# Kernel optimization log

Hardware: AMD Instinct MI355X
Metric: run time of the kernel (lower is better)

Reference implementation:

```python
import math
import jax, jax.numpy as jnp
from jax import lax

D_MODEL = 1024
BATCH = 4
SEQ = 8192
DEPTH = 4

S5_CHANNELS = D_MODEL // 2
S5_GROUP = 16
S5_GROUPS = S5_CHANNELS // S5_GROUP
S5_STATE = 64
DT_MIN = 1e-3
DT_MAX = 1e-1
DIL_WIDTH = D_MODEL // 2
DIL_HEAD_DIM = 64
DIL_HEADS = DIL_WIDTH // DIL_HEAD_DIM
DIL_PATTERNS = ((128, 1), (512, 4), (2048, 16))
BAND_BLOCK = 128
DIFF_HEAD_DIM = 64
DIFF_HEADS = D_MODEL // (2 * DIFF_HEAD_DIM)
DIFF_WIDTH = DIFF_HEADS * 2 * DIFF_HEAD_DIM
QUERY_BLOCK = 128
NUM_BUCKETS = 32
MAX_DISTANCE = 2048
BIAS_HEADS = DIL_HEADS + DIFF_HEADS
D_FF = -(-(8 * D_MODEL) // (3 * 256)) * 256
N_EVEN = (DEPTH + 1) // 2
N_ODD = DEPTH // 2
EVEN_IN = S5_CHANNELS + 3 * DIL_WIDTH
EVEN_OUT = S5_CHANNELS + DIL_WIDTH
EPS = 1e-6
NEG_INF = -1e30


def rms_norm(x, g):
    xf = x.astype(jnp.float32)
    inv = lax.rsqrt(jnp.mean(xf * xf, axis=-1, keepdims=True) + EPS)
    return (xf * inv).astype(x.dtype) * g


def rel_bucket(dist):
    max_exact = NUM_BUCKETS // 2
    d = jnp.maximum(dist, 0)
    scaled = (jnp.log(jnp.maximum(d, 1).astype(jnp.float32) / max_exact)
              / math.log(MAX_DISTANCE / max_exact) * (NUM_BUCKETS - max_exact))
    large = jnp.minimum(max_exact + scaled.astype(jnp.int32), NUM_BUCKETS - 1)
    return jnp.where(d < max_exact, d, large)


def swiglu(h, w_gate, w_up, w_down):
    return (jax.nn.silu(h @ w_gate) * (h @ w_up)) @ w_down


def s5_mixer(u, lam_re, lam_im, log_dt, b_re, b_im, c_re, c_im, d_skip, glu_w, glu_b):
    f32 = jnp.float32
    bn, s, _ = u.shape
    uf = u.astype(f32).reshape(bn, s, S5_GROUPS, S5_GROUP)
    lr = lam_re.astype(f32)
    li = lam_im.astype(f32)
    dt = jnp.exp(log_dt.astype(f32))[:, None]
    mag = jnp.exp(lr * dt)
    ar = mag * jnp.cos(li * dt)
    ai = mag * jnp.sin(li * dt)
    nr, ni = ar - 1.0, ai
    den = lr * lr + li * li
    cr = ((nr * lr + ni * li) / den)[..., None]
    ci = ((ni * lr - nr * li) / den)[..., None]
    br, bi = b_re.astype(f32), b_im.astype(f32)
    bbar_r = cr * br - ci * bi
    bbar_i = cr * bi + ci * br
    xr = jnp.einsum('bsgc,gpc->bsgp', uf, bbar_r)
    xi = jnp.einsum('bsgc,gpc->bsgp', uf, bbar_i)
    a_r = jnp.broadcast_to(ar, (1, s, S5_GROUPS, S5_STATE))
    a_i = jnp.broadcast_to(ai, (1, s, S5_GROUPS, S5_STATE))

    def combine(left, right):
        a1r, a1i, b1r, b1i = left
        a2r, a2i, b2r, b2i = right
        return (a2r * a1r - a2i * a1i,
                a2r * a1i + a2i * a1r,
                a2r * b1r - a2i * b1i + b2r,
                a2r * b1i + a2i * b1r + b2i)

    _, _, hr, hi = lax.associative_scan(combine, (a_r, a_i, xr, xi), axis=1)
    y = (jnp.einsum('bsgp,gcp->bsgc', hr, c_re.astype(f32))
         - jnp.einsum('bsgp,gcp->bsgc', hi, c_im.astype(f32)))
    y = y + d_skip.astype(f32).reshape(S5_GROUPS, S5_GROUP) * uf
    y = jax.nn.gelu(y.reshape(bn, s, S5_CHANNELS))
    y = y * jax.nn.sigmoid(y @ glu_w.astype(f32) + glu_b.astype(f32))
    return y.astype(u.dtype)


def dilated_branch(q, k, v, table, window, dilation):
    f32 = jnp.float32
    bn, s, h, hd = q.shape
    length = s // dilation
    n_blk = -(-length // BAND_BLOCK)
    lp = n_blk * BAND_BLOCK
    span = window // dilation

    def to_blocks(t):
        t = t.reshape(bn, length, dilation, h, -1).transpose(0, 2, 1, 3, 4)
        t = jnp.pad(t, ((0, 0), (0, 0), (0, lp - length), (0, 0), (0, 0)))
        return t.reshape(bn, dilation, n_blk, BAND_BLOCK, h, t.shape[-1])

    def with_prev(t):
        prev = jnp.pad(t, ((0, 0), (0, 0), (1, 0), (0, 0), (0, 0), (0, 0)))[:, :, :-1]
        return jnp.concatenate([prev, t], axis=3)

    qb = to_blocks(q)
    kb = with_prev(to_blocks(k))
    vb = with_prev(to_blocks(v))
    logits = jnp.einsum('brnqhe,brnkhe->brnhqk', qb, kb).astype(f32) * (hd ** -0.5)
    qi = jnp.arange(BAND_BLOCK)[:, None]
    kc = jnp.arange(2 * BAND_BLOCK)[None, :]
    steps = BAND_BLOCK + qi - kc
    in_band = (steps >= 0) & (steps <= span)
    exists = (jnp.arange(n_blk)[:, None, None] > 0) | (kc >= BAND_BLOCK)[None]
    mask = in_band[None] & exists
    bucket = rel_bucket(jnp.clip(steps, 0, span) * dilation)
    bias = jnp.transpose(table[bucket], (2, 0, 1)).astype(f32)
    logits = jnp.where(mask[None, None, :, None], logits + bias, NEG_INF)
    m = jnp.max(logits, axis=-1, keepdims=True)
    p = jnp.exp(logits - m)
    den = jnp.sum(p, axis=-1, keepdims=True)
    o = jnp.einsum('brnhqk,brnkhe->brnqhe', (p / den).astype(v.dtype), vb)
    lse = jnp.swapaxes((m + jnp.log(den))[..., 0], -1, -2)

    def from_blocks(t):
        t = t.reshape(bn, dilation, lp, h, -1)[:, :, :length]
        return t.transpose(0, 2, 1, 3, 4).reshape(bn, s, h, -1)

    return from_blocks(o.astype(f32)), from_blocks(lse[..., None])[..., 0]


def dilated_attention(q, k, v, table):
    outs, lses = [], []
    for window, dilation in DIL_PATTERNS:
        o, lse = dilated_branch(q, k, v, table, window, dilation)
        outs.append(o)
        lses.append(lse)
    alpha = jax.nn.softmax(jnp.stack(lses), axis=0)
    o = jnp.sum(alpha[..., None] * jnp.stack(outs), axis=0)
    return o.astype(q.dtype)


def diff_attention(q1, q2, k1, k2, v, table, lam):
    f32 = jnp.float32
    bn, s, h, hd = q1.shape
    n_blk = s // QUERY_BLOCK
    scale = hd ** -0.5
    kpos = jnp.arange(s)

    def to_blocks(t):
        return jnp.moveaxis(t.reshape(bn, n_blk, QUERY_BLOCK, h, hd), 1, 0)

    def one_block(args):
        q1b, q2b, start = args
        dist = (start + jnp.arange(QUERY_BLOCK))[:, None] - kpos[None, :]
        causal = dist >= 0
        bias = jnp.transpose(table[rel_bucket(dist)], (2, 0, 1)).astype(f32)

        def probs(qb, kk):
            lg = jnp.einsum('bqhe,bkhe->bhqk', qb, kk).astype(f32) * scale + bias
            return jax.nn.softmax(jnp.where(causal, lg, NEG_INF), axis=-1)

        a = probs(q1b, k1) - lam * probs(q2b, k2)
        return jnp.einsum('bhqk,bkhe->bqhe', a.astype(v.dtype), v)

    starts = jnp.arange(n_blk) * QUERY_BLOCK
    out = lax.map(one_block, (to_blocks(q1), to_blocks(q2), starts))
    return jnp.moveaxis(out, 0, 1).reshape(bn, s, h, 2 * hd)


def setup_inputs(seed: int = 0) -> dict:
    key = jax.random.key(seed)
    ks = jax.random.split(key, 32)
    f32 = jnp.float32
    nrm = lambda k, shape, scale: jax.random.normal(k, shape, f32) * scale
    n_idx = jnp.arange(S5_STATE, dtype=f32)
    return {
        "x": jax.random.normal(ks[0], (BATCH, SEQ, D_MODEL), f32),
        "rel_bias": nrm(ks[1], (NUM_BUCKETS, BIAS_HEADS), 0.2),
        "norm_mix": 1.0 + nrm(ks[2], (DEPTH, D_MODEL), 0.02),
        "norm_ffn": 1.0 + nrm(ks[3], (DEPTH, D_MODEL), 0.02),
        "norm_final": 1.0 + nrm(ks[4], (D_MODEL,), 0.02),
        "ffn_w_gate": nrm(ks[5], (DEPTH, D_MODEL, D_FF), D_MODEL ** -0.5),
        "ffn_w_up": nrm(ks[6], (DEPTH, D_MODEL, D_FF), D_MODEL ** -0.5),
        "ffn_w_down": nrm(ks[7], (DEPTH, D_FF, D_MODEL), D_FF ** -0.5),
        "even_w_in": nrm(ks[8], (N_EVEN, D_MODEL, EVEN_IN), D_MODEL ** -0.5),
        "even_w_out": nrm(ks[9], (N_EVEN, EVEN_OUT, D_MODEL), EVEN_OUT ** -0.5),
        "s5_lambda_re": -0.5 + nrm(ks[10], (N_EVEN, S5_GROUPS, S5_STATE), 0.01),
        "s5_lambda_im": math.pi * n_idx + nrm(ks[11], (N_EVEN, S5_GROUPS, S5_STATE), 0.01),
        "s5_log_dt": jax.random.uniform(ks[12], (N_EVEN, S5_GROUPS), f32,
                                        math.log(DT_MIN), math.log(DT_MAX)),
        "s5_b_re": nrm(ks[13], (N_EVEN, S5_GROUPS, S5_STATE, S5_GROUP), (2 * S5_GROUP) ** -0.5),
        "s5_b_im": nrm(ks[14], (N_EVEN, S5_GROUPS, S5_STATE, S5_GROUP), (2 * S5_GROUP) ** -0.5),
        "s5_c_re": nrm(ks[15], (N_EVEN, S5_GROUPS, S5_GROUP, S5_STATE), (2 * S5_STATE) ** -0.5),
        "s5_c_im": nrm(ks[16], (N_EVEN, S5_GROUPS, S5_GROUP, S5_STATE), (2 * S5_STATE) ** -0.5),
        "s5_d": nrm(ks[17], (N_EVEN, S5_CHANNELS), 1.0),
        "s5_glu_w": nrm(ks[18], (N_EVEN, S5_CHANNELS, S5_CHANNELS), S5_CHANNELS ** -0.5),
        "s5_glu_b": nrm(ks[19], (N_EVEN, S5_CHANNELS), 0.02),
        "odd_w_in": nrm(ks[20], (N_ODD, D_MODEL, 3 * DIFF_WIDTH), D_MODEL ** -0.5),
        "odd_w_out": nrm(ks[21], (N_ODD, DIFF_WIDTH, D_MODEL), DIFF_WIDTH ** -0.5),
        "diff_lambda_q1": nrm(ks[22], (N_ODD, DIFF_HEAD_DIM), 0.1),
        "diff_lambda_k1": nrm(ks[23], (N_ODD, DIFF_HEAD_DIM), 0.1),
        "diff_lambda_q2": nrm(ks[24], (N_ODD, DIFF_HEAD_DIM), 0.1),
        "diff_lambda_k2": nrm(ks[25], (N_ODD, DIFF_HEAD_DIM), 0.1),
        "diff_subln": 1.0 + nrm(ks[26], (N_ODD, 2 * DIFF_HEAD_DIM), 0.02),
    }


def reference(x, rel_bias, norm_mix, norm_ffn, norm_final, ffn_w_gate, ffn_w_up, ffn_w_down,
              even_w_in, even_w_out, s5_lambda_re, s5_lambda_im, s5_log_dt, s5_b_re, s5_b_im,
              s5_c_re, s5_c_im, s5_d, s5_glu_w, s5_glu_b, odd_w_in, odd_w_out,
              diff_lambda_q1, diff_lambda_k1, diff_lambda_q2, diff_lambda_k2, diff_subln):
    bn, s, _ = x.shape
    table_dil = rel_bias[:, :DIL_HEADS]
    table_diff = rel_bias[:, DIL_HEADS:]
    for layer in range(DEPTH):
        h = rms_norm(x, norm_mix[layer])
        if layer % 2 == 0:
            e = layer // 2
            z = h @ even_w_in[e]
            u = z[..., :S5_CHANNELS]
            q, k, v = jnp.split(z[..., S5_CHANNELS:], 3, axis=-1)
            y_a = s5_mixer(u, s5_lambda_re[e], s5_lambda_im[e], s5_log_dt[e], s5_b_re[e],
                           s5_b_im[e], s5_c_re[e], s5_c_im[e], s5_d[e], s5_glu_w[e], s5_glu_b[e])
            hs = (bn, s, DIL_HEADS, DIL_HEAD_DIM)
            y_b = dilated_attention(q.reshape(hs), k.reshape(hs), v.reshape(hs), table_dil)
            mixed = jnp.concatenate([y_a, y_b.reshape(bn, s, DIL_WIDTH)], axis=-1)
            x = x + mixed @ even_w_out[e]
        else:
            o = layer // 2
            lam_init = 0.8 - 0.6 * math.exp(-0.3 * layer)
            z = h @ odd_w_in[o]
            q, k, v = jnp.split(z, 3, axis=-1)
            q = q.reshape(bn, s, DIFF_HEADS, 2, DIFF_HEAD_DIM)
            k = k.reshape(bn, s, DIFF_HEADS, 2, DIFF_HEAD_DIM)
            v = v.reshape(bn, s, DIFF_HEADS, 2 * DIFF_HEAD_DIM)
            lam = (jnp.exp(jnp.sum(diff_lambda_q1[o].astype(jnp.float32) * diff_lambda_k1[o].astype(jnp.float32)))
                   - jnp.exp(jnp.sum(diff_lambda_q2[o].astype(jnp.float32) * diff_lambda_k2[o].astype(jnp.float32)))
                   + lam_init)
            att = diff_attention(q[..., 0, :], q[..., 1, :], k[..., 0, :], k[..., 1, :], v,
                                 table_diff, lam)
            att = rms_norm(att, diff_subln[o]) * (1.0 - lam_init)
            x = x + att.reshape(bn, s, DIFF_WIDTH) @ odd_w_out[o]
        x = x + swiglu(rms_norm(x, norm_ffn[layer]), ffn_w_gate[layer], ffn_w_up[layer],
                       ffn_w_down[layer])
    return rms_norm(x, norm_final)
```

## Files before the change

kernel.hip:

```cpp
#include <hip/hip_runtime.h>
#include <hip/hip_cooperative_groups.h>
#include <cstdio>
#include <cstdint>
namespace cg = cooperative_groups;

#define LAS __attribute__((address_space(3)))
typedef unsigned short bf16_t;
typedef short bf16x8 __attribute__((ext_vector_type(8)));
typedef short s16x4 __attribute__((ext_vector_type(4)));
typedef float f32x4 __attribute__((ext_vector_type(4)));
typedef float f32x16 __attribute__((ext_vector_type(16)));
typedef unsigned u32x4 __attribute__((ext_vector_type(4)));
typedef unsigned u32x2 __attribute__((ext_vector_type(2)));

namespace pg8 {
constexpr int BM = 256, BK = 64, HALF = 128, HTB = HALF * BK * 2, STAGE_BYTES = 8 * HTB, NXCD = 8, WGM = 8;
__host__ __device__ __forceinline__ int lds_byte(int r, int c) { const int st = (r >> 4) * 2 + (c >> 5), rr = r & 15, cc = c & 31, ob = rr * 64 + cc * 2; return st * 1024 + (ob ^ (((ob >> 9) & 1) << 5)); }
__host__ __device__ __forceinline__ void stage_rc(int b, int& R, int& C) { const int st = b / 1024, sb = b % 1024, swz = sb ^ (((sb >> 9) & 1) << 5); R = (st >> 1) * 16 + swz / 64; C = (st & 1) * 32 + (swz % 64) / 2; }
__host__ __device__ __forceinline__ int perm32(int rho) { const int n = rho >> 4, i = rho & 15; return 8 * (i >> 2) + 4 * n + (i & 3); }

struct Unit { int pm, pn; };
struct Gemm { const bf16_t* A; const bf16_t* Bt; int lda, ldb, K; };

struct StaticOrder {
    int nM, nN, nwg, G, c;
    __host__ __device__ void init(int M, int N, int G_, int c_) { nM = M / BM; nN = N / BM; nwg = nM * nN; G = G_; c = c_; }
    __host__ __device__ bool next(int i, Unit& u) const {
        const long L = (long)i * G + c; if (L >= nwg) return false;
        int wgid = (int)L; { const int q = nwg / NXCD, r = nwg % NXCD, xcd = wgid % NXCD, off = wgid / NXCD; wgid = (xcd < r ? xcd * (q + 1) : r * (q + 1) + (xcd - r) * q) + off; }
        const int nig = WGM * nN, gid = wgid / nig, fm = gid * WGM, gsz = (nM - fm) < WGM ? (nM - fm) : WGM;
        u.pm = fm + ((wgid % nig) % gsz); u.pn = (wgid % nig) / gsz; return true;
    }
    __device__ __forceinline__ void a_ready(const Unit&) const {}
    __device__ __forceinline__ void done(const Unit&) const {}
};
struct GroupOrder {
    int total, G, c, mi, nj;
    __device__ bool next(int i, Unit& u) const {
        const int L = i * G + c; if (L >= total) return false;
        const int per = mi * nj, g = L / per, r = L % per; u.pm = g * mi + r % mi; u.pn = g * nj + r / mi; return true;
    }
    __device__ __forceinline__ void a_ready(const Unit&) const {}
    __device__ __forceinline__ void done(const Unit&) const {}
};

__device__ __forceinline__ unsigned cvt_pk_bf16(float lo, float hi) { unsigned r; asm volatile("v_cvt_pk_bf16_f32 %0, %1, %2" : "=v"(r) : "v"(lo), "v"(hi)); return r; }

template <class Epi, class Sched>
__device__ __forceinline__ void gemm_phase(LAS unsigned char* lds, const Gemm g, const Sched& S, const Epi& E) {
    int tid_ = threadIdx.x; asm volatile("" : "+v"(tid_));
    const int tid = tid_, wid = __builtin_amdgcn_readfirstlane(tid >> 6), lane = tid & 63, wr = wid >> 2, wc = wid & 3, fr = lane & 15, fq = lane >> 4;
    const int K = g.K, nt = K / BK;
    unsigned voffA[2], voffB[2];
#pragma unroll
    for (int i = 0; i < 2; ++i) { int R, C; stage_rc(tid * 16 + i * 8192, R, C); const int Rb = Epi::PERM ? ((R & ~31) + perm32(R & 31)) : R;
        voffA[i] = (unsigned)(R * g.lda + C) * 2u; voffB[i] = (unsigned)(Rb * g.ldb + C) * 2u; }
    const size_t kstep = (size_t)(BK * 2);
    const size_t hstepA = (size_t)HALF * g.lda * 2, hstepB = (size_t)HALF * g.ldb * 2;
    const size_t tstepA = 2 * hstepA, tstepB = 2 * hstepB;
    const unsigned ldsw = (unsigned)wid * 1024u;
    const int aoff = lds_byte(wr * 64 + fr, fq * 8), boff = lds_byte(wc * 32 + fr, fq * 8);
#define PG8_SA(b, h) (((b) * 2 + (h)) * HTB)
#define PG8_SB(b, h) ((4 + (b) * 2 + (h)) * HTB)
#define PG8_STAGE(bufoff, gbase, voff) do { _Pragma("unroll") for (int _i = 0; _i < 2; ++_i) \
        __builtin_amdgcn_global_load_lds((const unsigned*)((const char*)(gbase) + (voff)[_i]), (LAS unsigned*)(lds + (bufoff) + ldsw + _i * 8192), 16, 0, 0); } while (0)
#define PG8_LDA(dst, b, h) do { _Pragma("unroll") for (int m = 0; m < 4; ++m) _Pragma("unroll") for (int k = 0; k < 2; ++k) dst[m][k] = *(const LAS bf16x8*)(lds + PG8_SA(b, h) + aoff + m * 2048 + k * 1024); } while (0)
#define PG8_LDB(dst, b, h) do { _Pragma("unroll") for (int n = 0; n < 2; ++n) _Pragma("unroll") for (int k = 0; k < 2; ++k) dst[n][k] = *(const LAS bf16x8*)(lds + PG8_SB(b, h) + boff + n * 2048 + k * 1024); } while (0)
#define PG8_MMA(ai, bj, At, Bt) do { __builtin_amdgcn_s_setprio(1); _Pragma("unroll") for (int m = 0; m < 4; ++m) _Pragma("unroll") for (int n = 0; n < 2; ++n) _Pragma("unroll") for (int k = 0; k < 2; ++k) \
        acc[ai][bj][m][n] = __builtin_amdgcn_mfma_f32_16x16x32_bf16(Bt[n][k], At[m][k], acc[ai][bj][m][n], 0, 0, 0); __builtin_amdgcn_s_setprio(0); } while (0)
#define PG8_WAIT_V(n) asm volatile("s_waitcnt vmcnt(" #n ")" ::: "memory")
#define PG8_WAIT_L(n) asm volatile("s_waitcnt lgkmcnt(" #n ")" ::: "memory")
#define PG8_BAR __builtin_amdgcn_s_barrier()
#define PG8_SCHED __builtin_amdgcn_sched_barrier(0)
    Unit cur, nxt; int ui = 0;
    if (!S.next(0, cur)) return;
    f32x4 acc[2][2][4][2];
#pragma unroll
    for (int a = 0; a < 2; ++a)
#pragma unroll
        for (int b = 0; b < 2; ++b)
#pragma unroll
            for (int m = 0; m < 4; ++m)
#pragma unroll
                for (int n = 0; n < 2; ++n) acc[a][b][m][n] = (f32x4){0.f, 0.f, 0.f, 0.f};
    bf16x8 At[4][2], B0[2][2], B1[2][2];
    const char* cA = (const char*)g.A + (size_t)cur.pm * tstepA; const char* cB = (const char*)g.Bt + (size_t)cur.pn * tstepB;
    S.a_ready(cur);
    PG8_STAGE(PG8_SB(0, 0), cB, voffB); PG8_STAGE(PG8_SB(0, 1), cB + hstepB, voffB); PG8_STAGE(PG8_SA(0, 0), cA, voffA); PG8_STAGE(PG8_SA(0, 1), cA + hstepA, voffA);
    if (wr == 1) PG8_BAR;
    PG8_WAIT_V(2); PG8_BAR;
    PG8_STAGE(PG8_SB(1, 0), cB + kstep, voffB); PG8_STAGE(PG8_SA(1, 0), cA + kstep, voffA); PG8_STAGE(PG8_SB(1, 1), cB + hstepB + kstep, voffB);
    PG8_WAIT_V(6); PG8_BAR;
    for (;;) {
        const bool has_next = S.next(ui + 1, nxt);
        const char* nA = has_next ? (const char*)g.A + (size_t)nxt.pm * tstepA : cA; const char* nB = has_next ? (const char*)g.Bt + (size_t)nxt.pn * tstepB : cB;
        for (int t = 0; t < nt; t += 2) {
            const bool last = (t == nt - 2);
            const char* a1 = cA + (size_t)(t + 1) * kstep;
            const char* a2 = last ? nA : cA + (size_t)(t + 2) * kstep; const char* b2 = last ? nB : cB + (size_t)(t + 2) * kstep;
            const char* a3 = a2 + kstep; const char* b3 = b2 + kstep;
            if (last && has_next) S.a_ready(nxt);
            PG8_LDB(B0, 0, 0); PG8_LDB(B1, 0, 1); PG8_SCHED; PG8_LDA(At, 0, 0); PG8_STAGE(PG8_SA(1, 1), a1 + hstepA, voffA);
            PG8_WAIT_V(8); PG8_WAIT_L(0); PG8_BAR; PG8_MMA(0, 0, At, B0); PG8_MMA(0, 1, At, B1); PG8_BAR; PG8_SCHED;
            PG8_LDA(At, 0, 1); PG8_STAGE(PG8_SB(0, 0), b2, voffB); PG8_STAGE(PG8_SB(0, 1), b2 + hstepB, voffB); PG8_STAGE(PG8_SA(0, 0), a2, voffA);
            PG8_WAIT_V(8); PG8_WAIT_L(0); PG8_BAR; PG8_MMA(1, 0, At, B0); PG8_MMA(1, 1, At, B1); PG8_BAR; PG8_SCHED;
            PG8_LDB(B0, 1, 0); PG8_LDB(B1, 1, 1); PG8_SCHED; PG8_LDA(At, 1, 0); PG8_STAGE(PG8_SA(0, 1), a2 + hstepA, voffA);
            PG8_WAIT_V(8); PG8_WAIT_L(0); PG8_BAR; PG8_MMA(0, 0, At, B0); PG8_MMA(0, 1, At, B1); PG8_BAR; PG8_SCHED;
            PG8_LDA(At, 1, 1); PG8_STAGE(PG8_SB(1, 0), b3, voffB); PG8_STAGE(PG8_SB(1, 1), b3 + hstepB, voffB); PG8_STAGE(PG8_SA(1, 0), a3, voffA);
            PG8_WAIT_V(8); PG8_WAIT_L(0); PG8_BAR; PG8_MMA(1, 0, At, B0); PG8_MMA(1, 1, At, B1); PG8_BAR; PG8_SCHED;
        }
        if (wr == 0) PG8_BAR;
        E(acc, cur, wr, wc, fr, fq); S.done(cur);
        if (!has_next) break;
#pragma unroll
        for (int a = 0; a < 2; ++a)
#pragma unroll
            for (int b = 0; b < 2; ++b)
#pragma unroll
                for (int m = 0; m < 4; ++m)
#pragma unroll
                    for (int n = 0; n < 2; ++n) acc[a][b][m][n] = (f32x4){0.f, 0.f, 0.f, 0.f};
        cur = nxt; cA = nA; cB = nB; ++ui;
        if (wr == 1) PG8_BAR;
    }
    PG8_WAIT_V(0);
    PG8_BAR;
#undef PG8_SA
#undef PG8_SB
#undef PG8_STAGE
#undef PG8_LDA
#undef PG8_LDB
#undef PG8_MMA
#undef PG8_WAIT_V
#undef PG8_WAIT_L
#undef PG8_BAR
#undef PG8_SCHED
}
}
using pg8::cvt_pk_bf16;

constexpr int NB = 4, SEQ = 8192, DM = 1024, NT = NB * SEQ, DFF = 2816;
constexpr int CH = 32, NCHUNK = NT / CH, CPB = SEQ / CH;
constexpr int UGP = 640;
constexpr float EPS = 1e-6f, LOG2E = 1.4426950408889634f, QSC = 0.125f * 1.4426950408889634f;

constexpr size_t al256(size_t x) { return (x + 255) & ~(size_t)255; }
constexpr size_t SZ_GU = (size_t)5632 * 1024 * 2, SZ_DN = (size_t)1024 * 2816 * 2, SZ_EIN = (size_t)2048 * 1024 * 2, SZ_SQ = (size_t)1024 * 1024 * 2,
                 SZ_GLU = (size_t)512 * 512 * 2, SZ_OIN = (size_t)3072 * 1024 * 2, SZ_BTY = (size_t)32 * 512 * 640 * 2, SZ_BTF = (size_t)32 * 256 * 512 * 2;
constexpr size_t WS_GU = 0, WS_DN = WS_GU + 4 * SZ_GU, WS_EIN = WS_DN + 4 * SZ_DN, WS_EOUT = WS_EIN + 2 * SZ_EIN, WS_GLU = WS_EOUT + 2 * SZ_SQ,
                 WS_OIN = WS_GLU + 2 * SZ_GLU, WS_OOUT = WS_OIN + 2 * SZ_OIN, WS_BTY = WS_OOUT + 2 * SZ_SQ, WS_BTF = WS_BTY + 2 * SZ_BTY,
                 WS_AL = WS_BTF + 2 * SZ_BTF, WS_LUTD = WS_AL + 32768, WS_MISC = WS_LUTD + 69632, WS_BAR = WS_MISC + 16384, WS_SS = WS_BAR + 16384,
                 WS_MIXED = WS_SS + (size_t)NT * 16 * 4, WS_Z = WS_MIXED + (size_t)NT * 1024 * 2,
                 WS_XB = WS_Z + (size_t)NT * 3072 * 2, WS_END = WS_XB + (size_t)3 * NT * 512 * 2 + (size_t)3 * NT * 8 * 4;
// ... 84 lines not shown
            float s = 0.f;
#pragma unroll
            for (int bj = 0; bj < 2; ++bj) {
                float v[8];
#pragma unroll
                for (int e = 0; e < 4; ++e) {
                    if (FP32BASE) { v[e] = acc[ai][bj][m][0][e] + b[r8 % 3][bj * 2][e]; v[4 + e] = acc[ai][bj][m][1][e] + b[r8 % 3][bj * 2 + 1][e]; }
                    else {
                        const unsigned hw = hv[r8 % 3][bj][e], lw = RES_LO ? lv[r8 % 3][bj][e] : 0u;
                        const float x0 = __uint_as_float(hw << 16) + __uint_as_float(lw << 16), x1 = __uint_as_float(hw & 0xffff0000u) + __uint_as_float(lw & 0xffff0000u);
                        const int e0 = 2 * e, e1 = 2 * e + 1;
                        v[e0] = (e0 < 4 ? acc[ai][bj][m][0][e0 & 3] : acc[ai][bj][m][1][e0 & 3]) + x0;
                        v[e1] = (e1 < 4 ? acc[ai][bj][m][0][e1 & 3] : acc[ai][bj][m][1][e1 & 3]) + x1;
                    }
                }
                u32x4 wh, wl;
#pragma unroll
                for (int k = 0; k < 4; ++k) {
                    const unsigned h2 = cvt_pk_bf16(v[2 * k], v[2 * k + 1]);
                    wh[k] = h2;
                    wl[k] = cvt_pk_bf16(v[2 * k] - __uint_as_float(h2 << 16), v[2 * k + 1] - __uint_as_float(h2 & 0xffff0000u));
                    s += v[2 * k] * v[2 * k] + v[2 * k + 1] * v[2 * k + 1];
                }
                *(u32x4*)(hi + (size_t)row * 1024 + colb + bj * 128) = wh;
                if (RES_LO) *(u32x4*)(lo_row(outbase, row) + colb + bj * 128) = wl;
            }
            s += __shfl_xor(s, 16); s += __shfl_xor(s, 32);
            if (fq == 0) ss[(size_t)row * 16 + u.pn * 4 + wc] = s;
        }
#undef ER_LD
    }
};
struct EpiSwiGLU {
    static constexpr bool PERM = true;
    const float* ss; bf16_t* act;
    __device__ __forceinline__ void operator()(const f32x4 (&acc)[2][2][4][2], const Unit& u, int wr, int wc, int fr, int fq) const {
        float rsv[2][4]; rows_rs(ss, u.pm * 256 + wr * 64, fr, fq, rsv);
#pragma unroll
        for (int ai = 0; ai < 2; ++ai)
#pragma unroll
            for (int m = 0; m < 4; ++m) {
                const int row = u.pm * 256 + ai * 128 + wr * 64 + m * 16 + fr;
                const float rs = rsv[ai][m];
                const int col = u.pn * 128 + wc * 32 + 8 * fq;
                float r[8];
#pragma unroll
                for (int n = 0; n < 2; ++n)
#pragma unroll
                    for (int e = 0; e < 4; ++e) {
                        const float g = acc[ai][0][m][n][e] * rs, up = acc[ai][1][m][n][e] * rs;
                        r[n * 4 + e] = g * up * __builtin_amdgcn_rcpf(1.0f + __expf(-g));
                    }
                u32x4 w; w.x = cvt_pk_bf16(r[0], r[1]); w.y = cvt_pk_bf16(r[2], r[3]); w.z = cvt_pk_bf16(r[4], r[5]); w.w = cvt_pk_bf16(r[6], r[7]);
                *(u32x4*)(act + (size_t)row * DFF + col) = w;
            }
    }
};
struct EpiS5State {
    static constexpr bool PERM = false;
    float* sst;
    __device__ __forceinline__ void operator()(const f32x4 (&acc)[2][2][4][2], const Unit& u, int wr, int wc, int fr, int fq) const {
#pragma unroll
        for (int ai = 0; ai < 2; ++ai)
#pragma unroll
            for (int m = 0; m < 4; ++m) {
                const int row = u.pm * 256 + ai * 128 + wr * 64 + m * 16 + fr;
#pragma unroll
                for (int n = 0; n < 2; ++n) {
                    const int col = wc * 32 + n * 16 + 4 * fq;
                    *(f32x4*)(sst + (size_t)row * 128 + col) = acc[ai][0][m][n];
                }
            }
    }
};
__device__ __forceinline__ float gelu_tanh(float x) {
    const float t = 1.5957691216057308f * (x + 0.044715f * x * x * x);
    return x * __builtin_amdgcn_rcpf(1.0f + __expf(-t));
}
struct EpiS5Y {
    static constexpr bool PERM = true;
    bf16_t* yg;
    __device__ __forceinline__ void operator()(const f32x4 (&acc)[2][2][4][2], const Unit& u, int wr, int wc, int fr, int fq) const {
        const int g = u.pm >> 2;
#pragma unroll
        for (int ai = 0; ai < 2; ++ai)
#pragma unroll
            for (int m = 0; m < 4; ++m) {
                const int chunk = (u.pm & 3) * 256 + ai * 128 + wr * 64 + m * 16 + fr;
#pragma unroll
                for (int bj = 0; bj < 2; ++bj) {
                    const int col = (u.pn & 1) * 256 + bj * 128 + wc * 32 + 8 * fq;
                    const int tok = chunk * CH + (col >> 4);
                    const f32x4 a = acc[ai][bj][m][0], b = acc[ai][bj][m][1];
                    u32x4 w; w.x = cvt_pk_bf16(gelu_tanh(a[0]), gelu_tanh(a[1])); w.y = cvt_pk_bf16(gelu_tanh(a[2]), gelu_tanh(a[3]));
                    w.z = cvt_pk_bf16(gelu_tanh(b[0]), gelu_tanh(b[1])); w.w = cvt_pk_bf16(gelu_tanh(b[2]), gelu_tanh(b[3]));
                    *(u32x4*)(yg + (size_t)tok * 512 + g * 16 + (col & 15)) = w;
                }
            }
    }
};
struct EpiGLU {
    static constexpr bool PERM = true;
    const bf16_t* yg; const float* bias; bf16_t* mixed;
    __device__ __forceinline__ void operator()(const f32x4 (&acc)[2][2][4][2], const Unit& u, int wr, int wc, int fr, int fq) const {
        const int rowb = u.pm * 256 + wr * 64 + fr, colb = u.pn * 256 + wc * 32 + 8 * fq;
        f32x4 bb[2][2];
#pragma unroll
// ... 226 lines not shown
    unsigned char* ws = A.ws;
    constexpr int T_GU = (1024 / 128) * (2816 / 128), T_DN = T_GU, T_EIN = 8 * 16, T_SQ = 64, T_GLU = 16, T_OIN = 8 * 24;
    constexpr int N_TR = 4 * (2 * T_GU + T_DN) + 2 * (T_EIN + T_SQ + T_GLU + T_OIN + T_SQ);
    constexpr int N_XB = NT / 8;
    for (int it = c; it < 65; it += G) {
        if (it < 64) { s5_prep_unit(A, it >> 5, it & 31, lds); continue; }
        float* lut = (float*)(ws + WS_LUTD);
        for (int i = tid; i < 8 * 2176; i += 512) { const int h = i / 2176, d = i % 2176 - 128; lut[i] = d < 0 ? -1e30f : A.in[1][rel_bucket(d) * 16 + 8 + h] * LOG2E; }
        {
            float* m = (float*)(ws + WS_MISC);
            m[256 + tid] = A.in[1][tid];
            m[1024 + tid] = A.in[4][tid]; m[1536 + tid] = A.in[4][512 + tid];
            m[2048 + tid] = A.in[19][tid]; m[2560 + tid] = A.in[19][512 + tid];
            if (tid < 256) m[3072 + tid] = A.in[26][tid];
        }
        if (wid < 2) {
            const int o = wid;
            float a = A.in[22][o * 64 + lane] * A.in[23][o * 64 + lane], b = A.in[24][o * 64 + lane] * A.in[25][o * 64 + lane];
            a = wave_sum(a); b = wave_sum(b);
            const float lam_init = 0.8f - 0.6f * expf(-0.3f * (float)(2 * o + 1));
            if (lane == 0) { float* m = (float*)(ws + WS_MISC); m[o * 2] = expf(a) - expf(b) + lam_init; m[o * 2 + 1] = 1.0f - lam_init; }
        }
    }
    __syncthreads();
    {
        LAS float* t = (LAS float*)lds;
        if (G == 256) { if (c >= 65) for (int it = c - 65; it < N_TR; it += G - 65) { TrDesc d0; tr_decode(A, it, d0); tr_tile(d0, tid, t); } }
        else for (int it = c; it < N_TR; it += G) { TrDesc d0; tr_decode(A, it, d0); tr_tile(d0, tid, t); }
    }
    for (int it = (G == 256 ? (c >= 65 ? c - 65 : N_XB) : c); it < N_XB; it += (G == 256 ? G - 65 : G)) {
        const int row = it * 8 + wid;
        const float* xr = A.in[0] + (size_t)row * 1024;
        bf16_t* xo = (bf16_t*)(ws + WS_XB) + (size_t)row * 1024;
        float s = 0.f;
#pragma unroll
        for (int i = 0; i < 4; ++i) {
            const f32x4 v = *(const f32x4*)(xr + i * 256 + lane * 4);
            s += (v[0] * v[0] + v[1] * v[1]) + (v[2] * v[2] + v[3] * v[3]);
            u32x2 w; w.x = cvt_pk_bf16(v[0], v[1]); w.y = cvt_pk_bf16(v[2], v[3]);
            *(u32x2*)(xo + i * 256 + lane * 4) = w;
        }
        s = wave_sum(s);
        if (lane < 16) ((float*)(ws + WS_SS))[(size_t)row * 16 + lane] = lane == 0 ? s : 0.f;
    }
}

constexpr int DA_KP = 144, DA_VP = 320, DA_K2 = 64 * DA_KP, DA_KST = 2 * DA_K2, DA_VST = 64 * DA_VP, DA_VOFF = 2 * DA_KST, DA_LUT = DA_VOFF + 3 * DA_VST, DA_Q = DA_LUT + 8704;
static_assert(DA_Q + 32768 <= LDS_BARW && 128 * 132 * 4 <= DA_LUT, "diff attention LDS map");
constexpr float DA_THR = 6.0f;
__device__ __forceinline__ s16x4 tr_read(LAS const unsigned char* p) {
    typedef short v4i16_t __attribute__((ext_vector_type(4)));
    return __builtin_bit_cast(s16x4, __builtin_amdgcn_ds_read_tr16_b64_v4i16((LAS v4i16_t*)p));
}
__device__ __forceinline__ void da_kload(bf16x8 (&kf)[8], LAS const unsigned char* kb) {
#pragma unroll
    for (int d = 0; d < 4; ++d) { kf[2 * d] = *(LAS const bf16x8*)(kb + d * 32); kf[2 * d + 1] = *(LAS const bf16x8*)(kb + 32 * DA_KP + d * 32); }
}
__device__ __forceinline__ void da_qk(f32x16& s0, f32x16& s1, const bf16x8 (&kf)[8], LAS const unsigned char* qb, LAS const float* lut, int qpos, int qrow0, int kt, int hh) {
    const int dmin = qrow0 - (kt * 64 + 63);
    if (dmin >= 1513) {
#pragma unroll
        for (int r = 0; r < 16; ++r) { s0[r] = 0.f; s1[r] = 0.f; }
    } else {
        LAS const float* lp = lut + (128 - 59 + qpos - kt * 64 - 4 * hh);
#pragma unroll
        for (int r = 0; r < 16; ++r) { const int cr = (r & 3) + 8 * (r >> 2); s0[r] = lp[59 - cr]; s1[r] = lp[27 - cr]; }
    }
#pragma unroll
    for (int d = 0; d < 4; ++d) {
        const bf16x8 q = *(LAS const bf16x8*)(qb + d * 1024);
        s0 = __builtin_amdgcn_mfma_f32_32x32x16_bf16(kf[2 * d], q, s0, 0, 0, 0);
        s1 = __builtin_amdgcn_mfma_f32_32x32x16_bf16(kf[2 * d + 1], q, s1, 0, 0, 0);
    }
}
__device__ __forceinline__ void da_pv(f32x16 (&oacc)[4], LAS const unsigned char* vb, const bf16x8 (&pf)[4]) {
#pragma unroll
    for (int sk = 0; sk < 4; ++sk) {
#pragma unroll
        for (int dv = 0; dv < 4; ++dv) {
            const s16x4 lo = tr_read(vb + (16 * sk) * DA_VP + dv * 64), hi = tr_read(vb + (16 * sk + 8) * DA_VP + dv * 64);
            const bf16x8 vf = (bf16x8){lo[0], lo[1], lo[2], lo[3], hi[0], hi[1], hi[2], hi[3]};
            oacc[dv] = __builtin_amdgcn_mfma_f32_32x32x16_bf16(vf, pf[sk], oacc[dv], 0, 0, 0);
        }
        __builtin_amdgcn_sched_barrier(0);
    }
}
__device__ __forceinline__ float max3f(float a, float b, float c) { return fmaxf(fmaxf(a, b), c); }
__device__ __forceinline__ void da_smax(f32x16& s0, f32x16& s1, LAS const float* lut, float bfar, int qpos, int qrow0, int kt, int hh,
                                        float& mref, float& lrun, f32x16 (&oacc)[4], bf16x8 (&pfp)[4], float& moff) {
    const float badd = (qrow0 - (kt * 64 + 63) >= 1513) ? bfar : 0.f;
    float ma = max3f(s0[0], s0[1], s0[2]), mb = max3f(s1[0], s1[1], s1[2]);
    ma = max3f(ma, s0[3], s0[4]); mb = max3f(mb, s1[3], s1[4]);
    ma = max3f(ma, s0[5], s0[6]); mb = max3f(mb, s1[5], s1[6]);
    ma = max3f(ma, s0[7], s0[8]); mb = max3f(mb, s1[7], s1[8]);
    ma = max3f(ma, s0[9], s0[10]); mb = max3f(mb, s1[9], s1[10]);
    ma = max3f(ma, s0[11], s0[12]); mb = max3f(mb, s1[11], s1[12]);
    ma = max3f(ma, s0[13], s0[14]); mb = max3f(mb, s1[13], s1[14]);
    float mx = max3f(ma, mb, fmaxf(s0[15], s1[15]));
    mx = fmaxf(mx, __shfl_xor(mx, 32)) + badd;
    if (__builtin_amdgcn_ballot_w64(mx > mref + DA_THR) != 0ull) {
        const float mnew = fmaxf(mref, mx), alpha = __builtin_amdgcn_exp2f(mref - mnew);
        mref = mnew; lrun *= alpha;
#pragma unroll
        for (int i = 0; i < 4; ++i)
#pragma unroll
            for (int r = 0; r < 16; ++r) oacc[i][r] *= alpha;
#pragma unroll
        for (int i = 0; i < 4; ++i) {
            u32x4 w = __builtin_bit_cast(u32x4, pfp[i]);
#pragma unroll
            for (int k = 0; k < 4; ++k) w[k] = cvt_pk_bf16(__uint_as_float(w[k] << 16) * alpha, __uint_as_float(w[k] & 0xffff0000u) * alpha);
            pfp[i] = __builtin_bit_cast(bf16x8, w);
        }
    }
    moff = mref - badd;
}
__device__ __forceinline__ void da_exp(f32x16& s0, f32x16& s1, float moff, float& lrun) {
    float pa = 0.f, pb = 0.f;
#pragma unroll
    for (int r = 0; r < 16; ++r) { s0[r] = __builtin_amdgcn_exp2f(s0[r] - moff); s1[r] = __builtin_amdgcn_exp2f(s1[r] - moff); pa += s0[r]; pb += s1[r]; }
    lrun += pa + pb;
}
__device__ __forceinline__ void da_pack(const f32x16& s0, const f32x16& s1, bf16x8 (&pf)[4]) {
#pragma unroll
    for (int k2 = 0; k2 < 2; ++k2) {
// ... 42 lines not shown
    const float lam = ((const float*)(A.ws + WS_MISC))[o * 2], oscale = ((const float*)(A.ws + WS_MISC))[o * 2 + 1];
    const float* subg = (const float*)(A.ws + WS_MISC) + 3072 + o * 128;
    LAS float* lut = (LAS float*)(lds + DA_LUT);
    LAS float* exch = (LAS float*)lds;
    constexpr int NUNITS = NB * 8 * 64;
    for (int ui = c; ui < NUNITS; ui += G) {
        int tid_u = tid_; asm volatile("" : "+v"(tid_u));
        const int tid = tid_u, lane = tid & 63, qi = lane & 31, hh = lane >> 5;
        const int round = ui / 256, cc = ui % 256;
        int qb, bh;
        if (G == 256) {
            const int x = cc & 7, j = cc >> 3; bh = (round >> 1) * 8 + x; qb = (round & 1) ? j : 63 - j; }
        else { qb = 63 - (ui >> 5); bh = ui & 31; }
        const int b = bh >> 3, h = bh & 7;
        const int nt = 2 * (qb + 1);
        const size_t tok0 = (size_t)b * SEQ;
        for (int i = tid; i < 544; i += 512) *(LAS f32x4*)(lut + i * 4) = *(const f32x4*)(lutg + h * 2176 + i * 4);
        LAS unsigned char* qfl = lds + DA_Q + wid * 4096 + lane * 16;
        {
            const bf16_t* qp = z + (tok0 + qb * 128 + qt * 32 + qi) * 3072 + h * 128 + st * 64 + hh * 8;
#pragma unroll
            for (int d = 0; d < 4; ++d) *(LAS bf16x8*)(qfl + d * 1024) = *(const bf16x8*)(qp + d * 16);
        }
        const int kr = tid >> 3, kc = tid & 7;
        const bf16_t* kp1 = z + (tok0 + kr) * 3072 + 1024 + h * 128 + kc * 8;
        const int vr0 = tid >> 4, vc = tid & 15;
        const bf16_t* vp = z + (tok0 + vr0) * 3072 + 2048 + h * 128 + vc * 8;
        const unsigned kwo = kr * DA_KP + kc * 16, vwo = vr0 * DA_VP + vc * 16;
        constexpr size_t TS = (size_t)64 * 3072;
        u32x4 rk1, rk2, rv0, rv1, bk1, bk2, bv0, bv1;
#define DA_LDK(t) do { rk1 = *(const u32x4*)(kp1 + (size_t)(t) * TS); rk2 = *(const u32x4*)(kp1 + (size_t)(t) * TS + 64); } while (0)
#define DA_LDV(t) do { rv0 = *(const u32x4*)(vp + (size_t)(t) * TS); rv1 = *(const u32x4*)(vp + (size_t)(t) * TS + (size_t)32 * 3072); } while (0)
#define DA_LDKB(t) do { bk1 = *(const u32x4*)(kp1 + (size_t)(t) * TS); bk2 = *(const u32x4*)(kp1 + (size_t)(t) * TS + 64); } while (0)
#define DA_LDVB(t) do { bv0 = *(const u32x4*)(vp + (size_t)(t) * TS); bv1 = *(const u32x4*)(vp + (size_t)(t) * TS + (size_t)32 * 3072); } while (0)
#define DA_STK(t) do { LAS unsigned char* sw_ = lds + ((t) & 1) * DA_KST; *(LAS u32x4*)(sw_ + kwo) = rk1; *(LAS u32x4*)(sw_ + DA_K2 + kwo) = rk2; } while (0)
#define DA_STV(t) do { LAS unsigned char* sw_ = lds + DA_VOFF + ((t) % 3) * DA_VST; *(LAS u32x4*)(sw_ + vwo) = rv0; *(LAS u32x4*)(sw_ + 32 * DA_VP + vwo) = rv1; } while (0)
        DA_LDK(0); DA_LDV(0); DA_STK(0); DA_STV(0);
        DA_LDK(1); DA_STK(1);
        __syncthreads();
        f32x16 oacc[4];
#pragma unroll
        for (int i = 0; i < 4; ++i)
#pragma unroll
            for (int r = 0; r < 16; ++r) oacc[i][r] = 0.f;
        float mref = -1e30f, lrun = 0.f, moff;
        const int qrow0 = qb * 128 + qt * 32, qpos = qrow0 + qi;
        const float bfar = lut[2175];
        const unsigned kro = st * DA_K2 + qi * DA_KP + hh * 16;
        const unsigned vro = DA_VOFF + (4 * hh + ((lane & 15) >> 2)) * DA_VP + (16 * ((lane >> 4) & 1) + 4 * (lane & 3)) * 2;
        f32x16 s0, s1;
        bf16x8 pfp[4];
#pragma unroll
        for (int i = 0; i < 4; ++i) pfp[i] = (bf16x8){0, 0, 0, 0, 0, 0, 0, 0};
        bf16x8 kf[8];
        da_kload(kf, lds + kro);
        da_qk(s0, s1, kf, qfl, lut, qpos, qrow0, 0, hh);
        __syncthreads();
        if (nt > 2) DA_LDK(2);
        DA_LDV(1);
        if (nt > 3) DA_LDKB(3);
        if (nt > 2) DA_LDVB(2);
        da_smax(s0, s1, lut, bfar, qpos, qrow0, 0, hh, mref, lrun, oacc, pfp, moff);
        da_exp(s0, s1, moff, lrun);
        da_pack(s0, s1, pfp);
        da_kload(kf, lds + DA_KST + kro);
        da_qk(s0, s1, kf, qfl, lut, qpos, qrow0, 1, hh);
        if (nt > 2) DA_STK(2);
        DA_STV(1);
        __syncthreads();
        rk1 = bk1; rk2 = bk2; rv0 = bv0; rv1 = bv1;
        for (int kt = 1; kt < nt; ++kt) {
            if (kt + 3 < nt) DA_LDKB(kt + 3);
            if (kt + 2 < nt) DA_LDVB(kt + 2);
            const int tn = kt + 1 < nt ? kt + 1 : nt - 1;
            da_kload(kf, lds + (tn & 1) * DA_KST + kro);
            __builtin_amdgcn_sched_barrier(0);
            da_smax(s0, s1, lut, bfar, qpos, qrow0, kt, hh, mref, lrun, oacc, pfp, moff);
            da_pvexp<true>(oacc, (unsigned)(size_t)(lds + vro + ((kt - 1) % 3) * DA_VST), pfp, s0, s1, moff, lrun);
            da_pack(s0, s1, pfp);
            da_qk(s0, s1, kf, qfl, lut, qpos, qrow0, tn, hh);
            if (kt + 2 < nt) DA_STK(kt + 2);
            if (kt + 1 < nt) DA_STV(kt + 1);
            __syncthreads();
            rk1 = bk1; rk2 = bk2; rv0 = bv0; rv1 = bv1;
        }
        da_pvexp<false>(oacc, (unsigned)(size_t)(lds + vro + ((nt - 1) % 3) * DA_VST), pfp, s0, s1, moff, lrun);
#undef DA_LDK
#undef DA_LDKB
#undef DA_LDVB
#undef DA_LDV
#undef DA_STK
#undef DA_STV
        __syncthreads();
        const float ltot = lrun + __shfl_xor(lrun, 32);
        const float inv = 1.0f / ltot;
        const int ql = qt * 32 + qi;
        if (st == 1) {
            const float f = inv * lam;
#pragma unroll
            for (int dv = 0; dv < 4; ++dv)
#pragma unroll
                for (int i = 0; i < 4; ++i) {
                    f32x4 v; v[0] = oacc[dv][4 * i] * f; v[1] = oacc[dv][4 * i + 1] * f; v[2] = oacc[dv][4 * i + 2] * f; v[3] = oacc[dv][4 * i + 3] * f;
                    *(LAS f32x4*)(exch + ql * 132 + dv * 32 + 8 * i + 4 * hh) = v;
                }
        }
        __syncthreads();
        if (st == 0) {
            float ssq = 0.f;
#pragma unroll
            for (int dv = 0; dv < 4; ++dv)
#pragma unroll
                for (int i = 0; i < 4; ++i) {
                    const f32x4 e = *(LAS const f32x4*)(exch + ql * 132 + dv * 32 + 8 * i + 4 * hh);
#pragma unroll
                    for (int j = 0; j < 4; ++j) { const float a = oacc[dv][4 * i + j] * inv - e[j]; oacc[dv][4 * i + j] = a; ssq += a * a; }
                }
            ssq += __shfl_xor(ssq, 32);
            const float rn = rsqrtf(ssq * (1.0f / 128.0f) + EPS) * oscale;
            bf16_t* op = mixed + (tok0 + qb * 128 + ql) * 1024 + h * 128;
#pragma unroll
            for (int dv = 0; dv < 4; ++dv)
#pragma unroll
                for (int i = 0; i < 4; ++i) {
                    const int d = dv * 32 + 8 * i + 4 * hh;
                    const f32x4 gg = *(const f32x4*)(subg + d);
                    u32x2 w; w.x = cvt_pk_bf16(oacc[dv][4 * i] * rn * gg[0], oacc[dv][4 * i + 1] * rn * gg[1]); w.y = cvt_pk_bf16(oacc[dv][4 * i + 2] * rn * gg[2], oacc[dv][4 * i + 3] * rn * gg[3]);
                    *(u32x2*)(op + d) = w;
                }
        }
        __syncthreads();
    }
}
// ... 298 lines not shown
#ifndef SKIP_DIL
                dilated_phase(A, lds, G, c);
#endif
            }
            xcd_barrier((unsigned*)(A.ws + WS_BAR), (volatile LAS unsigned*)(lds + LDS_BARW));
#ifndef SKIP_MS
            merge_scan_phase(A, e, G, c);
#endif
            xcd_barrier((unsigned*)(A.ws + WS_BAR), (volatile LAS unsigned*)(lds + LDS_BARW));
            {
                pg8::Gemm g{(const bf16_t*)(ws + WS_Z + ZO_UG), (const bf16_t*)(ws + WS_BTY + e * SZ_BTY), UGP, 640, 640};
                pg8::GroupOrder S{256, G, c, 4, 2};
                EpiS5Y E{(bf16_t*)(ws + WS_Z + ZO_YG)};
                pg8::gemm_phase(lds, g, S, E);
            }
            xcd_barrier((unsigned*)(A.ws + WS_BAR), (volatile LAS unsigned*)(lds + LDS_BARW));
            {
                pg8::Gemm g{(const bf16_t*)(ws + WS_Z + ZO_YG), (const bf16_t*)(ws + WS_GLU + e * SZ_GLU), 512, 512, 512}; pg8::StaticOrder S; S.init(NT, 512, G, c);
                EpiGLU E{(const bf16_t*)(ws + WS_Z + ZO_YG), (const float*)(ws + WS_MISC) + 2048 + e * 512, mixed};
                pg8::gemm_phase(lds, g, S, E);
            }
            xcd_barrier((unsigned*)(A.ws + WS_BAR), (volatile LAS unsigned*)(lds + LDS_BARW));
            {
                pg8::Gemm g{mixed, (const bf16_t*)(ws + WS_EOUT + e * SZ_SQ), 1024, 1024, 1024}; pg8::StaticOrder S; S.init(NT, 1024, G, c);
                if (layer == 0) { EpiRes<true> E{A.in[0], xb, A.out, ss}; pg8::gemm_phase(lds, g, S, E); }
                else { EpiRes<false> E{nullptr, xb, A.out, ss}; pg8::gemm_phase(lds, g, S, E); }
            }
            xcd_barrier((unsigned*)(A.ws + WS_BAR), (volatile LAS unsigned*)(lds + LDS_BARW));
        } else {
            {
                pg8::Gemm g{xb, (const bf16_t*)(ws + WS_OIN + e * SZ_OIN), 1024, 1024, 1024}; pg8::StaticOrder S; S.init(NT, 3072, G, c);
                EpiIn<0> E{ss, zb, nullptr};
                pg8::gemm_phase(lds, g, S, E);
            }
            xcd_barrier((unsigned*)(A.ws + WS_BAR), (volatile LAS unsigned*)(lds + LDS_BARW));
#ifndef SKIP_DIFF
            diff_attn_phase(A, lds, e, G, c);
#endif
            xcd_barrier((unsigned*)(A.ws + WS_BAR), (volatile LAS unsigned*)(lds + LDS_BARW));
            {
                pg8::Gemm g{mixed, (const bf16_t*)(ws + WS_OOUT + e * SZ_SQ), 1024, 1024, 1024}; pg8::StaticOrder S; S.init(NT, 1024, G, c);
                EpiRes<false> E{nullptr, xb, A.out, ss};
                pg8::gemm_phase(lds, g, S, E);
            }
            xcd_barrier((unsigned*)(A.ws + WS_BAR), (volatile LAS unsigned*)(lds + LDS_BARW));
        }
        {
            pg8::Gemm g{xb, (const bf16_t*)(ws + WS_GU + layer * SZ_GU), 1024, 1024, 1024}; pg8::StaticOrder S; S.init(NT, 5632, G, c);
            EpiSwiGLU E{ss, zb};
            pg8::gemm_phase(lds, g, S, E);
        }
        xcd_barrier((unsigned*)(A.ws + WS_BAR), (volatile LAS unsigned*)(lds + LDS_BARW));
        {
            pg8::Gemm g{zb, (const bf16_t*)(ws + WS_DN + layer * SZ_DN), DFF, DFF, DFF}; pg8::StaticOrder S; S.init(NT, 1024, G, c);
            EpiRes<false> E{nullptr, xb, A.out, ss};
            pg8::gemm_phase(lds, g, S, E);
        }
        xcd_barrier((unsigned*)(A.ws + WS_BAR), (volatile LAS unsigned*)(lds + LDS_BARW));
    }
    final_phase(A, G, c);
}

extern "C" void kernel_launch(void* const* d_in, const int* in_sizes, int n_in, void* d_out, int out_size, void* d_ws, size_t ws_size, hipStream_t stream) {
    static int grid = 0;
    if (grid == 0) {
        if (n_in != 27 || out_size != NT * 1024 || ws_size < WS_END) { fprintf(stderr, "kernel_launch: unexpected shapes (n_in %d out %d ws %zu need %zu)\n", n_in, out_size, ws_size, (size_t)WS_END); grid = -1; return; }
        int dev = 0, cus = 0, per_cu = 0;
        hipGetDevice(&dev);
        hipDeviceGetAttribute(&cus, hipDeviceAttributeMultiprocessorCount, dev);
        if (hipFuncSetAttribute((const void*)trunk_fwd, hipFuncAttributeMaxDynamicSharedMemorySize, LDS_BYTES) != hipSuccess) { fprintf(stderr, "kernel_launch: hipFuncSetAttribute failed\n"); grid = -1; return; }
        if (hipOccupancyMaxActiveBlocksPerMultiprocessor(&per_cu, (const void*)trunk_fwd, 512, LDS_BYTES) != hipSuccess || per_cu < 1) { fprintf(stderr, "kernel_launch: occupancy query says %d\n", per_cu); per_cu = 1; }
        (void)hipGetLastError();
        grid = cus;
    }
    if (grid < 0) return;
    Args a{};
    for (int i = 0; i < 27; ++i) a.in[i] = (const float*)d_in[i];
    a.out = (float*)d_out; a.ws = (unsigned char*)d_ws;
    if (hipMemsetAsync((char*)d_ws + WS_BAR, 0, 16384, stream) != hipSuccess) { fprintf(stderr, "kernel_launch: memset failed\n"); return; }
    void* args[] = {&a};
    hipError_t err = hipLaunchCooperativeKernel((const void*)trunk_fwd, dim3(grid), dim3(512), args, LDS_BYTES, stream);
    if (err != hipSuccess) fprintf(stderr, "cooperative launch failed: %s (grid %d)\n", hipGetErrorString(err), grid);
}
```

Before: 6.268 ms.

## Store SwiGLU activations in blocked tile layout and drop K-fragment register prefetch

The SwiGLU epilogue now writes its activation in a tiled layout made of 256-row by 32-column contiguous blocks, and the down-projection GEMM reads A through a new a_blk mode with matching offsets and strides. Each staged A tile then comes from one contiguous region instead of 256 strided rows, which should improve global-load locality and coalescing. Separately, the diff-attention loop no longer prefetches K fragments into registers ahead of the softmax step and instead reads them from LDS inside the QK routine. That frees registers at the cost of exposing LDS latency.

Measured after the change: 6.251 ms, median of 2. Within noise of the previous version (-0.3%).

```diff
diff --git a/kernel.hip b/kernel.hip
--- a/kernel.hip
+++ b/kernel.hip
@@ -20,7 +20,7 @@
 __host__ __device__ __forceinline__ int perm32(int rho) { const int n = rho >> 4, i = rho & 15; return 8 * (i >> 2) + 4 * n + (i & 3); }
 
 struct Unit { int pm, pn; };
-struct Gemm { const bf16_t* A; const bf16_t* Bt; int lda, ldb, K; };
+struct Gemm { const bf16_t* A; const bf16_t* Bt; int lda, ldb, K; int a_blk = 0; };
 
 struct StaticOrder {
     int nM, nN, nwg, G, c;
@@ -54,10 +54,11 @@
     unsigned voffA[2], voffB[2];
 #pragma unroll
     for (int i = 0; i < 2; ++i) { int R, C; stage_rc(tid * 16 + i * 8192, R, C); const int Rb = Epi::PERM ? ((R & ~31) + perm32(R & 31)) : R;
-        voffA[i] = (unsigned)(R * g.lda + C) * 2u; voffB[i] = (unsigned)(Rb * g.ldb + C) * 2u; }
+        voffA[i] = g.a_blk ? (unsigned)((C >> 5) * 8192 + R * 32 + (C & 31)) * 2u : (unsigned)(R * g.lda + C) * 2u; voffB[i] = (unsigned)(Rb * g.ldb + C) * 2u; }
     const size_t kstep = (size_t)(BK * 2);
-    const size_t hstepA = (size_t)HALF * g.lda * 2, hstepB = (size_t)HALF * g.ldb * 2;
-    const size_t tstepA = 2 * hstepA, tstepB = 2 * hstepB;
+    const size_t kstepA = g.a_blk ? (size_t)32768 : kstep;
+    const size_t hstepA = g.a_blk ? (size_t)8192 : (size_t)HALF * g.lda * 2, hstepB = (size_t)HALF * g.ldb * 2;
+    const size_t tstepA = g.a_blk ? (size_t)(g.K / BK) * 32768 : 2 * hstepA, tstepB = 2 * hstepB;
     const unsigned ldsw = (unsigned)wid * 1024u;
     const int aoff = lds_byte(wr * 64 + fr, fq * 8), boff = lds_byte(wc * 32 + fr, fq * 8);
 #define PG8_SA(b, h) (((b) * 2 + (h)) * HTB)
@@ -89,16 +90,16 @@
     PG8_STAGE(PG8_SB(0, 0), cB, voffB); PG8_STAGE(PG8_SB(0, 1), cB + hstepB, voffB); PG8_STAGE(PG8_SA(0, 0), cA, voffA); PG8_STAGE(PG8_SA(0, 1), cA + hstepA, voffA);
     if (wr == 1) PG8_BAR;
     PG8_WAIT_V(2); PG8_BAR;
-    PG8_STAGE(PG8_SB(1, 0), cB + kstep, voffB); PG8_STAGE(PG8_SA(1, 0), cA + kstep, voffA); PG8_STAGE(PG8_SB(1, 1), cB + hstepB + kstep, voffB);
+    PG8_STAGE(PG8_SB(1, 0), cB + kstep, voffB); PG8_STAGE(PG8_SA(1, 0), cA + kstepA, voffA); PG8_STAGE(PG8_SB(1, 1), cB + hstepB + kstep, voffB);
     PG8_WAIT_V(6); PG8_BAR;
     for (;;) {
         const bool has_next = S.next(ui + 1, nxt);
         const char* nA = has_next ? (const char*)g.A + (size_t)nxt.pm * tstepA : cA; const char* nB = has_next ? (const char*)g.Bt + (size_t)nxt.pn * tstepB : cB;
         for (int t = 0; t < nt; t += 2) {
             const bool last = (t == nt - 2);
-            const char* a1 = cA + (size_t)(t + 1) * kstep;
-            const char* a2 = last ? nA : cA + (size_t)(t + 2) * kstep; const char* b2 = last ? nB : cB + (size_t)(t + 2) * kstep;
-            const char* a3 = a2 + kstep; const char* b3 = b2 + kstep;
+            const char* a1 = cA + (size_t)(t + 1) * kstepA;
+            const char* a2 = last ? nA : cA + (size_t)(t + 2) * kstepA; const char* b2 = last ? nB : cB + (size_t)(t + 2) * kstep;
+            const char* a3 = a2 + kstepA; const char* b3 = b2 + kstep;
             if (last && has_next) S.a_ready(nxt);
             PG8_LDB(B0, 0, 0); PG8_LDB(B1, 0, 1); PG8_SCHED; PG8_LDA(At, 0, 0); PG8_STAGE(PG8_SA(1, 1), a1 + hstepA, voffA);
             PG8_WAIT_V(8); PG8_WAIT_L(0); PG8_BAR; PG8_MMA(0, 0, At, B0); PG8_MMA(0, 1, At, B1); PG8_BAR; PG8_SCHED;
@@ -289,7 +290,7 @@
                         r[n * 4 + e] = g * up * __builtin_amdgcn_rcpf(1.0f + __expf(-g));
                     }
                 u32x4 w; w.x = cvt_pk_bf16(r[0], r[1]); w.y = cvt_pk_bf16(r[2], r[3]); w.z = cvt_pk_bf16(r[4], r[5]); w.w = cvt_pk_bf16(r[6], r[7]);
-                *(u32x4*)(act + (size_t)row * DFF + col) = w;
+                *(u32x4*)(act + ((size_t)(((row >> 8) * (DFF / 64) + (col >> 6)) * 2 + ((col >> 5) & 1)) * 8192 + (row & 255) * 32 + (col & 31))) = w;
             }
     }
 };
@@ -622,11 +623,7 @@
     typedef short v4i16_t __attribute__((ext_vector_type(4)));
     return __builtin_bit_cast(s16x4, __builtin_amdgcn_ds_read_tr16_b64_v4i16((LAS v4i16_t*)p));
 }
-__device__ __forceinline__ void da_kload(bf16x8 (&kf)[8], LAS const unsigned char* kb) {
-#pragma unroll
-    for (int d = 0; d < 4; ++d) { kf[2 * d] = *(LAS const bf16x8*)(kb + d * 32); kf[2 * d + 1] = *(LAS const bf16x8*)(kb + 32 * DA_KP + d * 32); }
-}
-__device__ __forceinline__ void da_qk(f32x16& s0, f32x16& s1, const bf16x8 (&kf)[8], LAS const unsigned char* qb, LAS const float* lut, int qpos, int qrow0, int kt, int hh) {
+__device__ __forceinline__ void da_qk(f32x16& s0, f32x16& s1, LAS const unsigned char* kb, LAS const unsigned char* qb, LAS const float* lut, int qpos, int qrow0, int kt, int hh) {
     const int dmin = qrow0 - (kt * 64 + 63);
     if (dmin >= 1513) {
 #pragma unroll
@@ -638,9 +635,10 @@
     }
 #pragma unroll
     for (int d = 0; d < 4; ++d) {
+        const bf16x8 a0 = *(LAS const bf16x8*)(kb + d * 32), a1 = *(LAS const bf16x8*)(kb + 32 * DA_KP + d * 32);
         const bf16x8 q = *(LAS const bf16x8*)(qb + d * 1024);
-        s0 = __builtin_amdgcn_mfma_f32_32x32x16_bf16(kf[2 * d], q, s0, 0, 0, 0);
-        s1 = __builtin_amdgcn_mfma_f32_32x32x16_bf16(kf[2 * d + 1], q, s1, 0, 0, 0);
+        s0 = __builtin_amdgcn_mfma_f32_32x32x16_bf16(a0, q, s0, 0, 0, 0);
+        s1 = __builtin_amdgcn_mfma_f32_32x32x16_bf16(a1, q, s1, 0, 0, 0);
     }
 }
 __device__ __forceinline__ void da_pv(f32x16 (&oacc)[4], LAS const unsigned char* vb, const bf16x8 (&pf)[4]) {
@@ -789,9 +787,7 @@
         bf16x8 pfp[4];
 #pragma unroll
         for (int i = 0; i < 4; ++i) pfp[i] = (bf16x8){0, 0, 0, 0, 0, 0, 0, 0};
-        bf16x8 kf[8];
-        da_kload(kf, lds + kro);
-        da_qk(s0, s1, kf, qfl, lut, qpos, qrow0, 0, hh);
+        da_qk(s0, s1, lds + kro, qfl, lut, qpos, qrow0, 0, hh);
         __syncthreads();
         if (nt > 2) DA_LDK(2);
         DA_LDV(1);
@@ -800,8 +796,7 @@
         da_smax(s0, s1, lut, bfar, qpos, qrow0, 0, hh, mref, lrun, oacc, pfp, moff);
         da_exp(s0, s1, moff, lrun);
         da_pack(s0, s1, pfp);
-        da_kload(kf, lds + DA_KST + kro);
-        da_qk(s0, s1, kf, qfl, lut, qpos, qrow0, 1, hh);
+        da_qk(s0, s1, lds + DA_KST + kro, qfl, lut, qpos, qrow0, 1, hh);
         if (nt > 2) DA_STK(2);
         DA_STV(1);
         __syncthreads();
@@ -809,13 +804,10 @@
         for (int kt = 1; kt < nt; ++kt) {
             if (kt + 3 < nt) DA_LDKB(kt + 3);
             if (kt + 2 < nt) DA_LDVB(kt + 2);
-            const int tn = kt + 1 < nt ? kt + 1 : nt - 1;
-            da_kload(kf, lds + (tn & 1) * DA_KST + kro);
-            __builtin_amdgcn_sched_barrier(0);
             da_smax(s0, s1, lut, bfar, qpos, qrow0, kt, hh, mref, lrun, oacc, pfp, moff);
             da_pvexp<true>(oacc, (unsigned)(size_t)(lds + vro + ((kt - 1) % 3) * DA_VST), pfp, s0, s1, moff, lrun);
             da_pack(s0, s1, pfp);
-            da_qk(s0, s1, kf, qfl, lut, qpos, qrow0, tn, hh);
+            { const int tn = kt + 1 < nt ? kt + 1 : nt - 1; da_qk(s0, s1, lds + (tn & 1) * DA_KST + kro, qfl, lut, qpos, qrow0, tn, hh); }
             if (kt + 2 < nt) DA_STK(kt + 2);
             if (kt + 1 < nt) DA_STV(kt + 1);
             __syncthreads();
@@ -1220,7 +1212,7 @@
         }
         xcd_barrier((unsigned*)(A.ws + WS_BAR), (volatile LAS unsigned*)(lds + LDS_BARW));
         {
-            pg8::Gemm g{zb, (const bf16_t*)(ws + WS_DN + layer * SZ_DN), DFF, DFF, DFF}; pg8::StaticOrder S; S.init(NT, 1024, G, c);
+            pg8::Gemm g{zb, (const bf16_t*)(ws + WS_DN + layer * SZ_DN), DFF, DFF, DFF, 1}; pg8::StaticOrder S; S.init(NT, 1024, G, c);
             EpiRes<false> E{nullptr, xb, A.out, ss};
             pg8::gemm_phase(lds, g, S, E);
         }
```
